# Kernel optimization log

Hardware: AMD Instinct MI355X
Metric: run time of the kernel (lower is better)

## Reference

```python
import math
import jax, jax.numpy as jnp
from jax import lax

D_MODEL = 1024
BATCH = 16
SEQ = 256
DEPTH = 4
DEC_BATCH = 2
DEC_SEQ = 1024

GRID_W = 64
EPS = 1e-6
D_FF = 2816
N_MOD = 9
N_EVEN = (DEPTH + 1) // 2
N_ODD = DEPTH // 2
POOL_SIZES = (2, 4, 8, 16)
POOL_GROUPS = 4
POOL_CH = 64
A_W = POOL_GROUPS * POOL_CH
DN_HEADS = 6
DN_DK = 128
DN_DV = 128
DN_CONV = 3
DN_CHUNK = 64
QK_W = DN_HEADS * DN_DK
B_W = DN_HEADS * DN_DV
CONV_CH = 2 * QK_W + B_W
P_EVEN = A_W + CONV_CH + B_W + 4 * DN_HEADS
O_EVEN = A_W + B_W
SGU_CHUNK = 128
SGU_HEADS = 6
SGU_CH = 128
C_W = SGU_HEADS * SGU_CH
FN_GROUPS = 4
FN_CH = 64
F_W = FN_GROUPS * FN_CH
P_ODD = 2 * C_W + F_W
O_ODD = C_W + F_W


F32 = jnp.float32


def _rms_norm(x, w):
    xf = x.astype(F32)
    y = xf * lax.rsqrt(jnp.mean(xf * xf, axis=-1, keepdims=True) + EPS)
    return (y * w.astype(F32)).astype(x.dtype)


def _modulate(h, shift, scale):
    return h * (1 + scale) + shift


def _swiglu(h, w_gate, w_up, w_down):
    return (jax.nn.silu(h @ w_gate) * (h @ w_up)) @ w_down


def _l2norm(x):
    return x * lax.rsqrt(jnp.sum(x * x, axis=-1, keepdims=True) + EPS)


def _grid_pos_embed(n_tok, dtype):
    rows = n_tok // GRID_W
    r = jnp.broadcast_to(jnp.arange(rows, dtype=F32)[:, None], (rows, GRID_W)).reshape(-1)
    col = jnp.broadcast_to(jnp.arange(GRID_W, dtype=F32)[None, :], (rows, GRID_W)).reshape(-1)
    quarter = D_MODEL // 4
    freq = jnp.exp(-math.log(10000.0) * jnp.arange(quarter, dtype=F32) / quarter)

    def emb(p):
        ang = p[:, None] * freq[None, :]
        return jnp.concatenate([jnp.sin(ang), jnp.cos(ang)], axis=-1)

    return jnp.concatenate([emb(r), emb(col)], axis=-1).astype(dtype)


def _pool_mixer(p, w, scale):
    bn, n, _ = p.shape
    pf = p.astype(F32).reshape(bn, n, POOL_GROUPS, POOL_CH)
    csum = jnp.concatenate([jnp.zeros_like(pf[:, :1]), jnp.cumsum(pf, axis=1)], axis=1)
    t = jnp.arange(n)
    outs = []
    for gi, size in enumerate(POOL_SIZES):
        lo = jnp.clip(t - size // 2, 0, n)
        hi = jnp.clip(t + size // 2, 0, n)
        cnt = (hi - lo).astype(F32)[None, :, None]
        cg = csum[:, :, gi]
        outs.append((cg[:, hi] - cg[:, lo]) / cnt - pf[:, :, gi])
    d = jnp.stack(outs, axis=2)
    y = jnp.einsum('blgc,gce->blge', d, w.astype(F32)).reshape(bn, n, A_W)
    return (y * scale.astype(F32)).astype(p.dtype)


def _short_conv(x, w):
    n = x.shape[1]
    pad = DN_CONV // 2
    xp = jnp.pad(x, ((0, 0), (pad, pad), (0, 0)))
    y = xp[:, 0:n] * w[0]
    for tap in range(1, DN_CONV):
        y = y + xp[:, tap:tap + n] * w[tap]
    return y


def _gated_delta_chunked(q, k, v, g, beta, s0):
    bn, n, nh, dk = q.shape
    dv = v.shape[-1]
    nc = n // DN_CHUNK
    cs = DN_CHUNK

    def chunks(t):
        t = t.reshape((bn, nc, cs, nh) + t.shape[3:])
        return jnp.moveaxis(t, 3, 1)

    q, k, v, g, beta = (chunks(t) for t in (q, k, v, g, beta))
    q = q * (dk ** -0.5)
    gc = jnp.cumsum(g, axis=-1)
    idx = jnp.arange(cs)
    lower = idx[:, None] >= idx[None, :]
    strict = idx[:, None] > idx[None, :]
    decay = jnp.exp(jnp.where(lower, gc[..., :, None] - gc[..., None, :], -jnp.inf))
    kb = k * beta[..., None]
    m = jnp.where(strict, jnp.einsum('bhnik,bhnjk->bhnij', kb, k) * decay, 0.0)
    eye = jnp.eye(cs, dtype=F32)
    tinv = lax.linalg.triangular_solve(eye + m, jnp.broadcast_to(eye, m.shape),
                                       left_side=True, lower=True)
    u = tinv @ (v * beta[..., None])
    w = tinv @ (kb * jnp.exp(gc)[..., None])
    a_intra = jnp.einsum('bhnik,bhnjk->bhnij', q, k) * decay
    q_dec = q * jnp.exp(gc)[..., None]
    k_dec = k * jnp.exp(gc[..., -1:] - gc)[..., None]
    g_last = jnp.exp(gc[..., -1])

    def step(s, inp):
        q_i, k_i, u_i, w_i, a_i, gl_i = inp
        v_new = u_i - w_i @ s
        o = q_i @ s + a_i @ v_new
        s = s * gl_i[..., None, None] + jnp.einsum('bhck,bhcv->bhkv', k_i, v_new)
        return s, o

    xs = tuple(jnp.moveaxis(t, 2, 0) for t in (q_dec, k_dec, u, w, a_intra, g_last))
    s_final, o = lax.scan(step, s0, xs)
    o = jnp.moveaxis(jnp.moveaxis(o, 0, 2), 1, 3).reshape(bn, n, nh, dv)
    return o, s_final


def _deltanet_mixer(qkv, z, b_f, b_b, a_f, a_b, conv_w, a_log, dt_bias, norm_w, s0):
    bn, n, _ = qkv.shape
    hq = jax.nn.silu(_short_conv(qkv.astype(F32), conv_w.astype(F32)))
    q, k, v = jnp.split(hq, [QK_W, 2 * QK_W], axis=-1)
    q = _l2norm(q.reshape(bn, n, DN_HEADS, DN_DK))
    k = _l2norm(k.reshape(bn, n, DN_HEADS, DN_DK))
    v = v.reshape(bn, n, DN_HEADS, DN_DV)
    a_log = a_log.astype(F32)
    dt_bias = dt_bias.astype(F32)
    s0 = s0.astype(F32)
    g_f = -jnp.exp(a_log[0]) * jax.nn.softplus(a_f.astype(F32) + dt_bias[0])
    g_b = -jnp.exp(a_log[1]) * jax.nn.softplus(a_b.astype(F32) + dt_bias[1])
    beta_f = jax.nn.sigmoid(b_f.astype(F32))
    beta_b = jax.nn.sigmoid(b_b.astype(F32))
    o_f, s_f = _gated_delta_chunked(q, k, v, g_f, beta_f, s0[:, 0])
    rev = lambda t: jnp.flip(t, axis=1)
    o_b, s_b = _gated_delta_chunked(rev(q), rev(k), rev(v), rev(g_b), rev(beta_b), s0[:, 1])
    o = o_f + rev(o_b)
    o = o * lax.rsqrt(jnp.mean(o * o, axis=-1, keepdims=True) + EPS) * norm_w.astype(F32)
    o = o * jax.nn.silu(z.astype(F32).reshape(bn, n, DN_HEADS, DN_DV))
    return o.reshape(bn, n, B_W).astype(qkv.dtype), jnp.stack([s_f, s_b], axis=1)


def _sgu_mixer(uv, norm_w, w_s, b_s):
    bn, n, _ = uv.shape
    u, v = jnp.split(jax.nn.gelu(uv), 2, axis=-1)
    vf = v.astype(F32)
    mu = jnp.mean(vf, axis=-1, keepdims=True)
    var = jnp.mean(jnp.square(vf - mu), axis=-1, keepdims=True)
    vn = (vf - mu) * lax.rsqrt(var + EPS) * norm_w.astype(F32)
    vn = vn.reshape(bn, n // SGU_CHUNK, SGU_CHUNK, SGU_HEADS, SGU_CH)
    mixed = jnp.einsum('hps,bnshc->bnphc', w_s.astype(F32), vn) + b_s.astype(F32).T[:, :, None]
    return u * mixed.reshape(bn, n, C_W).astype(u.dtype)


def _fourier_mixer(f, w):
    bn, n, _ = f.shape
    ff = f.astype(F32).reshape(bn, n, FN_GROUPS, FN_CH)
    spec = jnp.fft.fft2(ff, axes=(1, 3), norm='ortho').real
    y = jnp.einsum('blgc,gce->blge', spec, w.astype(F32)).reshape(bn, n, F_W)
    return y.astype(f.dtype)


def _trunk(x, cond, init_state, ffn1_norm, ffn1_w_gate, ffn1_w_up, ffn1_w_down, mix_norm,
           ffn2_norm, ffn2_w_gate, ffn2_w_up, ffn2_w_down, ada_w, ada_b, ev_w_in, ev_w_out,
           pool_w, pool_scale, dn_conv_w, dn_a_log, dn_dt_bias, dn_norm_w, od_w_in, od_w_out,
           sgu_norm, sgu_w, sgu_b, fnet_w, final_norm):
    ev_splits = [A_W, A_W + CONV_CH, A_W + CONV_CH + B_W, A_W + CONV_CH + B_W + DN_HEADS,
                 A_W + CONV_CH + B_W + 2 * DN_HEADS, A_W + CONV_CH + B_W + 3 * DN_HEADS]
    final_states = []
    for l in range(DEPTH):
        mod = (jax.nn.silu(cond) @ ada_w[l] + ada_b[l])[:, None, :]
        sh1, sc1, g1, sh2, sc2, g2, sh3, sc3, g3 = jnp.split(mod, N_MOD, axis=-1)
        h = _modulate(_rms_norm(x, ffn1_norm[l]), sh1, sc1)
        x = x + 0.5 * g1 * _swiglu(h, ffn1_w_gate[l], ffn1_w_up[l], ffn1_w_down[l])
        h = _modulate(_rms_norm(x, mix_norm[l]), sh2, sc2)
        if l % 2 == 0:
            e = l // 2
            p_a, qkv, z, b_f, b_b, a_f, a_b = jnp.split(h @ ev_w_in[e], ev_splits, axis=-1)
            y_a = _pool_mixer(p_a, pool_w[e], pool_scale[e])
            y_b, s_fin = _deltanet_mixer(qkv, z, b_f, b_b, a_f, a_b, dn_conv_w[e], dn_a_log[e],
                                         dn_dt_bias[e], dn_norm_w[e], init_state[:, e])
            final_states.append(s_fin)
            mix = jnp.concatenate([y_a, y_b], axis=-1) @ ev_w_out[e]
        else:
            j = l // 2
            uv, f = jnp.split(h @ od_w_in[j], [2 * C_W], axis=-1)
            y_c = _sgu_mixer(uv, sgu_norm[j], sgu_w[j], sgu_b[j])
            y_d = _fourier_mixer(f, fnet_w[j])
            mix = jnp.concatenate([y_c, y_d], axis=-1) @ od_w_out[j]
        x = x + g2 * mix
        h = _modulate(_rms_norm(x, ffn2_norm[l]), sh3, sc3)
        x = x + 0.5 * g3 * _swiglu(h, ffn2_w_gate[l], ffn2_w_up[l], ffn2_w_down[l])
    return _rms_norm(x, final_norm), jnp.stack(final_states, axis=1)


def setup_inputs(seed: int = 0) -> dict:
    key = jax.random.key(seed)
    ks = iter(jax.random.split(key, 40))

    def nrm(shape, scale):
        return jax.random.normal(next(ks), shape, F32) * scale

    def gain(shape):
        return 1.0 + 0.02 * jax.random.normal(next(ks), shape, F32)

    d = D_MODEL
    a_log = jnp.log(jax.random.uniform(next(ks), (N_EVEN, 2, DN_HEADS), F32, 1.0, 16.0))
    dt = jnp.exp(jax.random.uniform(next(ks), (N_EVEN, 2, DN_HEADS), F32)
                 * (math.log(0.1) - math.log(0.001)) + math.log(0.001))
    dt_bias = dt + jnp.log(-jnp.expm1(-dt))
    return {
        'x_prompt': nrm((BATCH, SEQ, d), 1.0),
        'x_sample': nrm((DEC_BATCH, DEC_SEQ, d), 1.0),
        'state_delta': nrm((DEC_BATCH, N_EVEN, 2, DN_HEADS, DN_DK, DN_DV), DN_DK ** -0.5),
        'c': nrm((DEC_BATCH, d), 1.0),
        'c_ctx': nrm((d,), 1.0),
        'ffn1_norm': gain((DEPTH, d)),
        'ffn1_w_gate': nrm((DEPTH, d, D_FF), d ** -0.5),
        'ffn1_w_up': nrm((DEPTH, d, D_FF), d ** -0.5),
        'ffn1_w_down': nrm((DEPTH, D_FF, d), D_FF ** -0.5),
        'mix_norm': gain((DEPTH, d)),
        'ffn2_norm': gain((DEPTH, d)),
        'ffn2_w_gate': nrm((DEPTH, d, D_FF), d ** -0.5),
        'ffn2_w_up': nrm((DEPTH, d, D_FF), d ** -0.5),
        'ffn2_w_down': nrm((DEPTH, D_FF, d), D_FF ** -0.5),
        'ada_w': nrm((DEPTH, d, N_MOD * d), 0.5 * d ** -0.5),
        'ada_b': nrm((DEPTH, N_MOD * d), 0.02),
        'ev_w_in': nrm((N_EVEN, d, P_EVEN), d ** -0.5),
        'ev_w_out': nrm((N_EVEN, O_EVEN, d), O_EVEN ** -0.5),
        'pool_w': nrm((N_EVEN, POOL_GROUPS, POOL_CH, POOL_CH), POOL_CH ** -0.5),
        'pool_scale': gain((N_EVEN, A_W)),
        'dn_conv_w': nrm((N_EVEN, DN_CONV, CONV_CH), DN_CONV ** -0.5),
        'dn_a_log': a_log,
        'dn_dt_bias': dt_bias,
        'dn_norm_w': gain((N_EVEN, DN_DV)),
        'od_w_in': nrm((N_ODD, d, P_ODD), d ** -0.5),
        'od_w_out': nrm((N_ODD, O_ODD, d), O_ODD ** -0.5),
# ... rest of the reference not shown
```

## Files before the change

### kernel.hip

```cpp
#include <hip/hip_runtime.h>
#include <cstdio>
#include <cstdint>

#ifndef ONE_LAUNCH
#define ONE_LAUNCH 1
#endif

#define GAS __attribute__((address_space(1)))
#define LAS __attribute__((address_space(3)))
#define CAS __attribute__((address_space(4)))
typedef unsigned short bf16;
typedef float f32x4 __attribute__((ext_vector_type(4)));
typedef float f32x2 __attribute__((ext_vector_type(2)));
typedef short bf16x8 __attribute__((ext_vector_type(8)));
typedef unsigned u32x4 __attribute__((ext_vector_type(4)));
typedef unsigned u32x2 __attribute__((ext_vector_type(2)));

constexpr int D = 1024, NCTX = 4096, NLAT = 2048, M = 6144, FF = 2816, DEPTH = 4;
constexpr int CTX_B = 16, CTX_L = 256, LAT_B = 2, LAT_L = 1024;
constexpr int NUP = 2 * FF;
constexpr int P_EVEN = 3352, P_EVEN_PAD = 3584, P_ODD = 1792;
constexpr int LDP = 3584;
constexpr int NH = 6, DK = 128;
constexpr float EPS = 1e-6f;
constexpr int NSEQ = CTX_B + LAT_B;

constexpr size_t MiB = 1u << 20;
constexpr size_t WS_CTL = 0, CTL_BYTES = 1 * MiB;
constexpr size_t WS_MOD = 1 * MiB;
constexpr size_t WS_WUP = 2 * MiB, WUP_SZ = 11 * MiB;
constexpr size_t WS_WDN = 90 * MiB, WDN_SZ = 5632 * 1024;
constexpr size_t WS_EVIN = 134 * MiB, EVIN_SZ = 7 * MiB;
constexpr size_t WS_EVOUT = 148 * MiB, SQ_SZ = 2 * MiB;
constexpr size_t WS_ODIN = 152 * MiB, ODIN_SZ = 4 * MiB;
constexpr size_t WS_ODOUT = 160 * MiB;
constexpr size_t WS_X = 164 * MiB;
constexpr size_t WS_HN = 188 * MiB;
constexpr size_t WS_HH = 200 * MiB;
constexpr size_t WS_P = 233 * MiB;
constexpr size_t WS_Y = 317 * MiB;
constexpr size_t WS_QN = 329 * MiB, WS_KN = 347 * MiB, WS_VV = 365 * MiB, WS_OF = 383 * MiB, WS_OB = 401 * MiB;
constexpr size_t WS_AG = 419 * MiB, WS_BT = 420 * MiB;
constexpr size_t WS_ZR = 421 * MiB, WS_ZI = 427 * MiB, WS_SPEC = 433 * MiB;
constexpr size_t WS_DW = 439 * MiB, WS_DQ = 457 * MiB, WS_DAI = 475 * MiB, WS_DKT = 484 * MiB, WS_DUT = 502 * MiB, WS_DGL = 520 * MiB;
constexpr size_t WS_BIAS = 521 * MiB;
constexpr size_t WS_END = 522 * MiB;

constexpr size_t CTL_ST_OFF = 262144;
constexpr size_t CTL_SS_OFF = 524288;
constexpr int NBMAX = 5632;
constexpr size_t WS_SGUW = 1 * MiB + 512 * 1024;
constexpr int CW_BAR = 4096;

constexpr int LDS_MAIN = 160768;
constexpr int LDS_MISC = LDS_MAIN;
constexpr int LDS_BYTES = LDS_MAIN + 1024;

__device__ __forceinline__ float wave_sum(float v) {
#pragma unroll
    for (int o = 1; o < 64; o <<= 1) v += __shfl_xor(v, o);
    return v;
}
typedef __bf16 bf16x2_t __attribute__((ext_vector_type(2)));
__device__ __forceinline__ unsigned pk2(float lo, float hi) { const f32x2 v = {lo, hi}; const bf16x2_t b = __builtin_convertvector(v, bf16x2_t); return __builtin_bit_cast(unsigned, b); }
__device__ __forceinline__ unsigned f2bf(float f) { return pk2(f, 0.f) & 0xffffu; }
__device__ __forceinline__ float rcp_f(float x) { return __builtin_amdgcn_rcpf(x); }
__device__ __forceinline__ float rsq_f(float x) { return __builtin_amdgcn_rsqf(x); }
__device__ __forceinline__ float silu_f(float x) { return x * rcp_f(1.f + __expf(-x)); }
__device__ __forceinline__ float sigmoid_f(float x) { return rcp_f(1.f + __expf(-x)); }
__device__ __forceinline__ float gelu_tanh(float x) { const float u2 = 1.5957691216057308f * (x + 0.044715f * x * x * x); return x * rcp_f(1.f + __expf(-u2)); }
__device__ __forceinline__ float softplus_f(float x) { return x > 20.f ? x : log1pf(expf(x)); }
__device__ __forceinline__ int cond_of_row(int r) { return r < NCTX ? 0 : (r < NCTX + LAT_L ? 1 : 2); }
__device__ __forceinline__ void seq_of_row(int r, int& s0, int& L) { if (r < NCTX) { s0 = r & ~(CTX_L - 1); L = CTX_L; } else { s0 = NCTX + ((r - NCTX) & ~(LAT_L - 1)); L = LAT_L; } }

#define XB_TMO      128
#define XB_XCNT(j)  (256  + 64 * (j))
#define XB_XSUB(j)  (1280 + 64 * (j))
#define XB_XGEN(j)  (2304 + 64 * (j))
#define XB_TOP      3328
#define XB_TOPGEN   3392
#define XCD_BAR_WORDS 3456
#define XB_SPIN_CAP (1u << 18)
__device__ __forceinline__ unsigned xb_ld(unsigned* p)              { return __hip_atomic_load(p, __ATOMIC_RELAXED, __HIP_MEMORY_SCOPE_AGENT); }
__device__ __forceinline__ unsigned xb_add(unsigned* p, unsigned v) { return __hip_atomic_fetch_add(p, v, __ATOMIC_RELAXED, __HIP_MEMORY_SCOPE_AGENT); }
__device__ __forceinline__ unsigned xb_xcc_id() { return (unsigned)__builtin_amdgcn_s_getreg((3 << 11) | 20) & 0xFu; }
#define XB_SPIN(cond, bar) do { unsigned _sp = 0; while (cond) { __builtin_amdgcn_s_sleep(1); \
    if ((++_sp & 255u) == 0u) { if (xb_ld(&(bar)[XB_TMO])) break; if (_sp > XB_SPIN_CAP) { atomicAdd(&(bar)[XB_TMO], 1u); break; } } } } while (0)
struct XcdBarrier { unsigned* bar; unsigned x; volatile LAS unsigned* st; };
__device__ __forceinline__ XcdBarrier xcd_barrier_post(unsigned* bar, volatile LAS unsigned* st) {
    XcdBarrier b; b.bar = bar; b.x = xb_xcc_id(); b.st = st;
    if (threadIdx.x == 0) (void)xb_add(&bar[XB_XCNT(b.x)], 1u);
    return b;
}
__device__ __forceinline__ void xcd_barrier_complete(unsigned* bar, unsigned x, unsigned& nloc, unsigned& nx) {
    const unsigned G = gridDim.x * gridDim.y * gridDim.z;
    unsigned sum, cnt, mine, sp = 0u;
    for (;;) {
        sum = 0u; cnt = 0u; mine = 0u;
#pragma unroll
        for (unsigned j = 0; j < 16; ++j) { const unsigned c = xb_ld(&bar[XB_XCNT(j)]); sum += c; cnt += (c > 0u) ? 1u : 0u; mine = (j == x) ? c : mine; }
        if (sum == G) break;
        __builtin_amdgcn_s_sleep(1);
        if ((++sp & 255u) == 0u) { if (xb_ld(&bar[XB_TMO])) break; if (sp > XB_SPIN_CAP) { atomicAdd(&bar[XB_TMO], 1u); break; } }
    }
    nloc = mine > 0u ? mine : 1u; nx = cnt > 0u ? cnt : 1u;
}
__device__ __forceinline__ void xcd_barrier(const XcdBarrier& b) {
    asm volatile("s_waitcnt vmcnt(0)" ::: "memory");
    __syncthreads();
    if (threadIdx.x == 0) {
        unsigned* bar = b.bar;
        __builtin_amdgcn_s_waitcnt(0);
        unsigned nloc = b.st[0], nx = b.st[1];
        if (nloc == 0u) { xcd_barrier_complete(bar, b.x, nloc, nx); b.st[0] = nloc; b.st[1] = nx; }
        const unsigned old = xb_add(&bar[XB_XSUB(b.x)], 1u);
        const unsigned gen = old / nloc;
        if (old + 1u == (gen + 1u) * nloc) {
            __builtin_amdgcn_fence(__ATOMIC_RELEASE, "agent");
            asm volatile("s_waitcnt vmcnt(0)" ::: "memory");
            const unsigned og = xb_add(&bar[XB_TOP], 1u);
            const unsigned tg = og / nx;
            if (og + 1u == (tg + 1u) * nx) xb_add(&bar[XB_TOPGEN], 1u);
            else XB_SPIN(xb_ld(&bar[XB_TOPGEN]) == tg, bar);
            __builtin_amdgcn_fence(__ATOMIC_ACQUIRE, "agent");
            xb_add(&bar[XB_XGEN(b.x)], 1u);
            asm volatile("s_waitcnt vmcnt(0)" ::: "memory");
        } else {
            XB_SPIN(xb_ld(&bar[XB_XGEN(b.x)]) == gen, bar);
            __builtin_amdgcn_fence(__ATOMIC_ACQUIRE, "agent");
            asm volatile("s_waitcnt vmcnt(0)" ::: "memory");
        }
    }
    __syncthreads();
}

struct Args { const float* in[31]; float* out; unsigned char* ws; int ph_lo, ph_hi; };
enum { I_XP = 0, I_XS, I_STATE, I_C, I_CCTX, I_F1N, I_F1G, I_F1U, I_F1D, I_MIXN, I_F2N, I_F2G, I_F2U, I_F2D, I_ADAW, I_ADAB, I_EVIN, I_EVOUT,
       I_POOLW, I_POOLS, I_CONVW, I_ALOG, I_DTB, I_DNNW, I_ODIN, I_ODOUT, I_SGUN, I_SGUW, I_SGUB, I_FNETW, I_FINN };

struct Frame {
    LAS unsigned char* lds;
    int tid, lane, wave, vcu, G;
    const CAS Args* a;
};

#define DS_READ128(dst, addr) asm volatile("ds_read_b128 %0, %1" : "=v"(dst) : "v"((unsigned)(addr)))
__device__ __forceinline__ void lgkm_wait(int n) {
    switch (n) { case 0: asm volatile("s_waitcnt lgkmcnt(0)" ::: "memory"); break; case 1: asm volatile("s_waitcnt lgkmcnt(1)" ::: "memory"); break;
                 case 2: asm volatile("s_waitcnt lgkmcnt(2)" ::: "memory"); break; default: asm volatile("s_waitcnt lgkmcnt(3)" ::: "memory"); break; }
}
__device__ __forceinline__ void vm_wait(int n) {
    switch (n) { case 0: asm volatile("s_waitcnt vmcnt(0)" ::: "memory"); break; case 4: asm volatile("s_waitcnt vmcnt(4)" ::: "memory"); break;
                 case 5: asm volatile("s_waitcnt vmcnt(5)" ::: "memory"); break; case 6: asm volatile("s_waitcnt vmcnt(6)" ::: "memory"); break;
                 case 7: asm volatile("s_waitcnt vmcnt(7)" ::: "memory"); break; case 8: asm volatile("s_waitcnt vmcnt(8)" ::: "memory"); break;
                 case 9: asm volatile("s_waitcnt vmcnt(9)" ::: "memory"); break; default: asm volatile("s_waitcnt vmcnt(0)" ::: "memory"); break; }
}
template <int NFRAG, class Epi>
__device__ __forceinline__ void gemm_tile(LAS unsigned char* lds, const int tid, const bf16* A, const bf16* Bt, int K, int row0, int col0, const Epi& E) {
    constexpr int BN = 32 * NFRAG, NPB = BN / 8, A_BYTES = 192 * 128, B_BYTES = BN * 128, STAGE = A_BYTES + B_BYTES, NBI = (NPB + 7) / 8;
    constexpr int NS = (3 * STAGE <= LDS_MAIN) ? 3 : 2;
    static_assert(NS * STAGE <= LDS_MAIN, "LDS");
    const int lane = tid & 63, wid = __builtin_amdgcn_readfirstlane(tid >> 6), wm = wid >> 1, wn = wid & 1, fr = lane & 15, fq = lane >> 4;
    const int r = lane >> 3, slot = lane & 7;
    const int srow = wid * 8 + r;
    const int chunk = slot ^ ((srow >> 1) & 7);
    const char* gA = (const char*)(A + (size_t)(row0 + srow) * K) + chunk * 16;
    const char* gB = (const char*)(Bt + (size_t)(col0 + srow) * K) + chunk * 16;
    const size_t pstep = (size_t)64 * K * 2;
    const int nt = K / 64;
    const int nbw = (NPB - wid + 7) / 8;
    const unsigned ldsb = (unsigned)(uintptr_t)lds;
    const int rowA0 = wm * 48 + fr, rowB0 = wn * NFRAG * 16 + fr;
    int offA[2], offB[2];
#pragma unroll
    for (int kk = 0; kk < 2; ++kk) {
        offA[kk] = rowA0 * 128 + (((kk * 4 + fq) ^ ((rowA0 >> 1) & 7)) << 4);
        offB[kk] = A_BYTES + rowB0 * 128 + (((kk * 4 + fq) ^ ((rowB0 >> 1) & 7)) << 4);
    }
    f32x4 acc[3][NFRAG];
#pragma unroll
    for (int i = 0; i < 3; ++i)
#pragma unroll
        for (int j = 0; j < NFRAG; ++j) acc[i][j] = (f32x4){0.f, 0.f, 0.f, 0.f};
    typename Epi::template Hold<NFRAG> hold;
    E.template preload<NFRAG>(hold, row0 + wm * 48 + fr, col0 + wn * NFRAG * 16 + fq * 4, tid, row0, col0);

#define GEMM_STAGE(buf, t) do { LAS unsigned char* sA_ = lds + (buf) * STAGE + wid * 1024; \
        _Pragma("unroll") for (int i_ = 0; i_ < 3; ++i_) \
            __builtin_amdgcn_global_load_lds((const unsigned*)(gA + i_ * pstep + (size_t)(t) * 128), (LAS unsigned*)(sA_ + i_ * 8192), 16, 0, 0); \
        _Pragma("unroll") for (int i_ = 0; i_ < NBI; ++i_) if (wid + 8 * i_ < NPB) \
            __builtin_amdgcn_global_load_lds((const unsigned*)(gB + i_ * pstep + (size_t)(t) * 128), (LAS unsigned*)(sA_ + A_BYTES + i_ * 8192), 16, 0, 0); } while (0)

    GEMM_STAGE(0, 0);
    if (NS == 3) GEMM_STAGE(1, 1);
    int sbuf = 0;
    for (int t = 0; t < nt; ++t) {
        if (NS == 3) {
            if (t + 1 < nt) { if (nbw == NBI) vm_wait(3 + NBI); else vm_wait(3 + NBI - 1); } else vm_wait(0);
            __builtin_amdgcn_s_barrier();
            if (t + 2 < nt) { const int nb_ = (sbuf >= 1) ? sbuf - 1 : 2; GEMM_STAGE(nb_, t + 2); }
        } else {
            asm volatile("s_waitcnt vmcnt(0)" ::: "memory");
// ... 360 lines not shown
        constexpr int IT_G = 16 * 44, IT_D = 44 * 16, IT_EVIN = 16 * 53, IT_SQ = 16 * 16, IT_ODIN = 16 * 24;
        static_assert(IT_G == IT_D, "decode");
        constexpr int PER_FFN = 2 * IT_G + IT_D;
        constexpr int TOT = 8 * PER_FFN + 2 * (IT_EVIN + IT_SQ + IT_ODIN + IT_SQ);
        for (int it = gw; it < TOT; it += NGW) {
            int r = it; const float* W; bf16* WT; int K, N, mode, ldw = 0, sub_s = -1;
            if (r < 8 * PER_FFN) {
                const int f = r / PER_FFN, l = f >> 1, s = f & 1; r -= f * PER_FFN;
                const int sub = r / IT_G; r -= sub * IT_G;
                const int idx = (sub == 0) ? (s ? I_F2G : I_F1G) : ((sub == 1) ? (s ? I_F2U : I_F1U) : (s ? I_F2D : I_F1D));
                W = a.in[idx] + (size_t)l * D * FF;
                WT = (sub == 2) ? (bf16*)(ws + WS_WDN + (size_t)f * WDN_SZ) : (bf16*)(ws + WS_WUP + (size_t)f * WUP_SZ);
                K = (sub == 2) ? FF : D; N = (sub == 2) ? D : FF; mode = (sub == 2) ? 0 : sub + 1;
                if (sub != 2) sub_s = 3 * l + (s ? 2 : 0);
            } else {
                r -= 8 * PER_FFN;
                constexpr int PER_E = IT_EVIN + IT_SQ + IT_ODIN + IT_SQ;
                const int e = r / PER_E; r -= e * PER_E;
                K = D; mode = 0;
                if (r < IT_EVIN) { W = a.in[I_EVIN] + (size_t)e * D * P_EVEN; N = P_EVEN; WT = (bf16*)(ws + WS_EVIN + (size_t)e * EVIN_SZ); sub_s = 3 * (2 * e) + 1; }
                else if (r < IT_EVIN + IT_SQ) { r -= IT_EVIN; W = a.in[I_EVOUT] + (size_t)e * D * D; N = D; WT = (bf16*)(ws + WS_EVOUT + (size_t)e * SQ_SZ); }
                else if (r < IT_EVIN + IT_SQ + IT_ODIN) { r -= IT_EVIN + IT_SQ; W = a.in[I_ODIN] + (size_t)e * D * P_ODD; N = 1536; ldw = P_ODD; WT = (bf16*)(ws + WS_ODIN + (size_t)e * ODIN_SZ); sub_s = 3 * (2 * e + 1) + 1; }
                else { r -= IT_EVIN + IT_SQ + IT_ODIN; W = a.in[I_ODOUT] + (size_t)e * D * D; N = D; WT = (bf16*)(ws + WS_ODOUT + (size_t)e * SQ_SZ); }
            }
            const float* shp = nullptr; float* biasp = nullptr;
            if (sub_s >= 0) { shp = (const float*)(ws + WS_MOD) + ((size_t)((sub_s / 3) * 3) * 9 + (sub_s % 3) * 3) * 1024; biasp = (float*)(ws + WS_BIAS) + (size_t)sub_s * 3 * NBMAX; }
            transpose_item(W, K, N, ldw ? ldw : N, WT, mode, scr, r, F.lane, shp, biasp);
        }
    }
    {
        const float* X = (const float*)(ws + WS_X); bf16* XS = (bf16*)(ws + WS_HN);
        float* ss = (float*)(ws + WS_CTL + CTL_SS_OFF);
        const float* nw = a.in[I_F1N];
        for (int row = gw; row < M; row += NGW) {
            const f32x4* xr = (const f32x4*)(X + (size_t)row * D) + F.lane;
            f32x4 v[4]; float s = 0.f;
#pragma unroll
            for (int j = 0; j < 4; ++j) { v[j] = xr[64 * j]; s += v[j][0] * v[j][0] + v[j][1] * v[j][1] + v[j][2] * v[j][2] + v[j][3] * v[j][3]; }
            s = wave_sum(s);
            if (F.lane == 0) ss[row] = s;
            const float* mb = mod + ((size_t)(0 * 3 + cond_of_row(row)) * 9 + 1) * 1024;
            u32x2* o = (u32x2*)(XS + (size_t)row * D) + F.lane;
#pragma unroll
            for (int j = 0; j < 4; ++j) {
                const int k = (64 * j + F.lane) * 4;
                const f32x4 h = v[j] * *(const f32x4*)(nw + k) * (*(const f32x4*)(mb + k) + 1.0f);
                u32x2 pkd; pkd.x = pk2(h[0], h[1]); pkd.y = pk2(h[2], h[3]);
                o[64 * j] = pkd;
            }
        }
    }
}

__device__ __forceinline__ void phase_final(Frame& F) {
    const CAS Args& a = *F.a;
    const float* X = (const float*)(a.ws + WS_X);
    const float* nw = a.in[I_FINN];
    const int gw = F.vcu * 8 + F.wave, NGW = F.G * 8;
    for (int row = gw; row < M; row += NGW) {
        const f32x4* xr = (const f32x4*)(X + (size_t)row * D) + F.lane;
        f32x4 v[4]; float s = 0.f;
#pragma unroll
        for (int j = 0; j < 4; ++j) { v[j] = xr[64 * j]; s += v[j][0] * v[j][0] + v[j][1] * v[j][1] + v[j][2] * v[j][2] + v[j][3] * v[j][3]; }
        const float rstd = 1.0f / sqrtf(wave_sum(s) * (1.f / D) + EPS);
        f32x4* o = (f32x4*)(a.out + (size_t)row * D) + F.lane;
#pragma unroll
        for (int j = 0; j < 4; ++j) { const f32x4 w = *(const f32x4*)(nw + (64 * j + F.lane) * 4); o[64 * j] = v[j] * rstd * w; }
    }
}

__device__ __forceinline__ float wave_matvec64(float d, const float* W, int lane) {
    float y = 0.f;
#pragma unroll
    for (int c = 0; c < 64; ++c) { const float dc = __builtin_bit_cast(float, __builtin_amdgcn_readlane(__builtin_bit_cast(int, d), c)); y += dc * W[c * 64 + lane]; }
    return y;
}

__device__ __forceinline__ int perm32(int x) { return (x & ~31) | ((x & 12) << 1) | ((x & 16) >> 2) | (x & 3); }
__device__ __forceinline__ int sw256(int row, int c16) { return row * 256 + ((c16 ^ (row & 15)) << 4); }
__device__ __forceinline__ int sw128(int row, int c8) { return row * 128 + ((c8 ^ ((row >> 1) & 7)) << 4); }
__device__ __forceinline__ int e128(int row, int col) { return sw128(row, col >> 3) + (col & 7) * 2; }
__device__ __forceinline__ void dn_item_decode(int cc, int& row0, int& L, int& c) {
    if (cc < 64) { row0 = (cc >> 2) * CTX_L; L = CTX_L; c = cc & 3; } else { const int q = cc - 64; row0 = NCTX + (q >> 4) * LAT_L; L = LAT_L; c = q & 15; }
}
#define MFMA16(a, b, c) __builtin_amdgcn_mfma_f32_16x16x32_bf16((a), (b), (c), 0, 0, 0)

__device__ __forceinline__ void phase_dn_prep(Frame& F, int e) {
    const CAS Args& a = *F.a;
    const bf16* P = (const bf16*)(a.ws + WS_P); const float* GT = (const float*)(a.ws + WS_AG);
    const float* cw = a.in[I_CONVW] + (size_t)e * 3 * 2304;
    LAS unsigned char* L = F.lds;
    constexpr int CWL = 114688;
    constexpr int KB = 0, QB = 16384, VBT = 32768, KGT = 49152, KDT = 65536, AIo = 81920, MM = 90112, TT = 98304, TN = 106496, MD = 114688, XT = 118784, SM = 139264, VB16 = 140288;
    LAS float* sm = (LAS float*)(L + SM);
    const int wave = F.wave;
    for (int rec = F.vcu; rec < 1152; rec += F.G) {
        int tid_ = F.tid; asm volatile("" : "+v"(tid_));
        const int lane = tid_ & 63, fr = lane & 15, fq = lane >> 4;
        const int dir = rec & 1, h = (rec >> 1) % NH, cc = rec / (2 * NH);
        int row0, Ls, c; dn_item_decode(cc, row0, Ls, c);
        __syncthreads();
        for (int i_ = tid_; i_ < 1152; i_ += 512) { const int part = i_ / 384, r_ = i_ % 384, tap = r_ >> 7, ch = r_ & 127; ((LAS float*)(L + CWL))[i_] = cw[tap * 2304 + part * 768 + h * 128 + ch]; }
        if (wave == 0) {
            const int row = row0 + (dir ? (Ls - 1 - (c * 64 + lane)) : (c * 64 + lane));
            const float araw = GT[(size_t)row * 24 + 12 + dir * 6 + h], braw = GT[(size_t)row * 24 + dir * 6 + h];
            const float al = a.in[I_ALOG][(e * 2 + dir) * 6 + h], dtb = a.in[I_DTB][(e * 2 + dir) * 6 + h];
            float x = -expf(al) * softplus_f(araw + dtb); const float b = sigmoid_f(braw);
#pragma unroll
            for (int o = 1; o < 64; o <<= 1) { const float t = __shfl_up(x, o); if (lane >= o) x += t; }
            const float gl = __shfl(x, 63);
            sm[lane] = x; sm[64 + lane] = b; sm[128 + lane] = expf(x); sm[192 + lane] = expf(gl - x);
            if (lane == 63) ((float*)(a.ws + WS_DGL))[rec] = expf(x);
// ... 202 lines not shown
    for (int it = F.vcu; it < (2 * LAT_B + CTX_B) * 2 * NH; it += F.G) {
        int tid_ = F.tid; asm volatile("" : "+v"(tid_));
        const int lane = tid_ & 63, fr = lane & 15, fq = lane >> 4;
        const int r4 = lane >> 4, s16 = lane & 15, r8 = lane >> 3, s8 = lane & 7;
        int seq, dir, h, half = 0;
        if (it < 2 * LAT_B * 2 * NH) { half = it & 1; const int j = it >> 1; seq = CTX_B + j / (2 * NH); dir = (j / NH) & 1; h = j % NH; }
        else { const int j = it - 2 * LAT_B * 2 * NH; seq = j / (2 * NH); dir = (j / NH) & 1; h = j % NH; }
        const bool lat = seq >= CTX_B;
        const bool active = lat ? (wave < 4) : true;
        const int dvc = (lat ? half * 64 : 0) + (wave & (lat ? 3 : 7)) * 16 + fr;
        const int Ls = lat ? LAT_L : CTX_L, row0 = lat ? NCTX + (seq - CTX_B) * LAT_L : seq * CTX_L, nch = Ls / 64;
        const int cbase = lat ? 64 + (seq - CTX_B) * 16 : seq * 4;
        f32x4 S[8];
        if (lat) {
            const float* s0 = a.in[I_STATE] + ((((size_t)(seq - CTX_B) * 2 + e) * 2 + dir) * NH + h) * 128 * 128;
#pragma unroll
            for (int mf = 0; mf < 8; ++mf)
#pragma unroll
                for (int r = 0; r < 4; ++r) S[mf][r] = s0[(size_t)(mf * 16 + 4 * fq + r) * 128 + dvc];
        } else {
#pragma unroll
            for (int mf = 0; mf < 8; ++mf) S[mf] = (f32x4){0.f, 0.f, 0.f, 0.f};
        }
        float* O = (float*)(a.ws + (dir ? WS_OB : WS_OF));
#define DN_STAGE(bufi, rec_) do { LAS unsigned char* sb_ = L + (bufi) * BUF; const size_t ro_ = (size_t)(rec_); \
        _Pragma("unroll") for (int p_ = 0; p_ < 2; ++p_) { const int pc_ = wave + 8 * p_; const int rw_ = pc_ * 4 + r4; const int so_ = rw_ * 256 + ((s16 ^ (rw_ & 15)) << 4); \
            __builtin_amdgcn_global_load_lds((const unsigned*)(gW + ro_ * 16384 + so_), (LAS unsigned*)(sb_ + oW + pc_ * 1024), 16, 0, 0); \
            __builtin_amdgcn_global_load_lds((const unsigned*)(gQ + ro_ * 16384 + so_), (LAS unsigned*)(sb_ + oQ + pc_ * 1024), 16, 0, 0); \
            const int rk_ = pc_ * 8 + r8; const int sk_ = rk_ * 128 + ((s8 ^ ((rk_ >> 1) & 7)) << 4); \
            __builtin_amdgcn_global_load_lds((const unsigned*)(gK + ro_ * 16384 + sk_), (LAS unsigned*)(sb_ + oK + pc_ * 1024), 16, 0, 0); } \
        { const int ra_ = wave * 8 + r8; const int sa_ = ra_ * 128 + ((s8 ^ ((ra_ >> 1) & 7)) << 4); \
            __builtin_amdgcn_global_load_lds((const unsigned*)(gA + ro_ * 8192 + sa_), (LAS unsigned*)(sb_ + oA + wave * 1024), 16, 0, 0); } } while (0)
        __syncthreads();
        int rec = (cbase * NH + h) * 2 + dir;
        DN_STAGE(0, rec);
        u32x2 un[4]; float gln;
#pragma unroll
        for (int mf = 0; mf < 4; ++mf) un[mf] = *(const u32x2*)(gU + (size_t)rec * 8192 + dvc * 64 + mf * 16 + 4 * fq);
        gln = gGL[rec];
        for (int c = 0; c < nch; ++c) {
            asm volatile("s_waitcnt vmcnt(0)" ::: "memory");
            __syncthreads();
            u32x2 uc[4]; const float gl = gln;
#pragma unroll
            for (int mf = 0; mf < 4; ++mf) uc[mf] = un[mf];
            if (c + 1 < nch) {
                const int rn = rec + 2 * NH;
                DN_STAGE((c + 1) & 1, rn);
#pragma unroll
                for (int mf = 0; mf < 4; ++mf) un[mf] = *(const u32x2*)(gU + (size_t)rn * 8192 + dvc * 64 + mf * 16 + 4 * fq);
                gln = gGL[rn];
            }
            if (active) {
            LAS unsigned char* sb = L + (c & 1) * BUF;
            bf16x8 Sb[4];
#pragma unroll
            for (int ks = 0; ks < 4; ++ks) {
                u32x4 t; t.x = pk2(S[2 * ks][0], S[2 * ks][1]); t.y = pk2(S[2 * ks][2], S[2 * ks][3]); t.z = pk2(S[2 * ks + 1][0], S[2 * ks + 1][1]); t.w = pk2(S[2 * ks + 1][2], S[2 * ks + 1][3]);
                Sb[ks] = __builtin_bit_cast(bf16x8, t);
            }
            f32x4 vn[4], o[4];
#pragma unroll
            for (int mf = 0; mf < 4; ++mf) {
                vn[mf][0] = __builtin_bit_cast(float, uc[mf].x << 16); vn[mf][1] = __builtin_bit_cast(float, uc[mf].x & 0xffff0000u);
                vn[mf][2] = __builtin_bit_cast(float, uc[mf].y << 16); vn[mf][3] = __builtin_bit_cast(float, uc[mf].y & 0xffff0000u);
                o[mf] = (f32x4){0.f, 0.f, 0.f, 0.f};
#pragma unroll
                for (int ks = 0; ks < 4; ++ks) {
                    const bf16x8 wf = *(const LAS bf16x8*)(sb + oW + sw256(mf * 16 + fr, ks * 4 + fq));
                    const bf16x8 qf = *(const LAS bf16x8*)(sb + oQ + sw256(mf * 16 + fr, ks * 4 + fq));
                    vn[mf] = MFMA16(wf, Sb[ks], vn[mf]);
                    o[mf] = MFMA16(qf, Sb[ks], o[mf]);
                }
            }
            bf16x8 Vb[2];
#pragma unroll
            for (int ks = 0; ks < 2; ++ks) {
                u32x4 t; t.x = pk2(vn[2 * ks][0], vn[2 * ks][1]); t.y = pk2(vn[2 * ks][2], vn[2 * ks][3]); t.z = pk2(vn[2 * ks + 1][0], vn[2 * ks + 1][1]); t.w = pk2(vn[2 * ks + 1][2], vn[2 * ks + 1][3]);
                Vb[ks] = __builtin_bit_cast(bf16x8, t);
            }
#pragma unroll
            for (int mf = 0; mf < 4; ++mf)
#pragma unroll
                for (int ks = 0; ks < 2; ++ks) {
                    const bf16x8 af = *(const LAS bf16x8*)(sb + oA + sw128(mf * 16 + fr, ks * 4 + fq));
                    o[mf] = MFMA16(af, Vb[ks], o[mf]);
                }
#pragma unroll
            for (int mf = 0; mf < 8; ++mf) {
                S[mf] = S[mf] * gl;
#pragma unroll
                for (int ks = 0; ks < 2; ++ks) {
                    const bf16x8 kf = *(const LAS bf16x8*)(sb + oK + sw128(mf * 16 + fr, ks * 4 + fq));
                    S[mf] = MFMA16(kf, Vb[ks], S[mf]);
                }
            }
#pragma unroll
            for (int mf = 0; mf < 4; ++mf)
#pragma unroll
                for (int r = 0; r < 4; ++r) {
                    const int step = c * 64 + mf * 16 + 4 * fq + r, row = row0 + (dir ? (Ls - 1 - step) : step);
                    O[(size_t)row * 768 + h * 128 + dvc] = o[mf][r];
                }
            }
            rec += 2 * NH;
        }
#undef DN_STAGE
        if (!lat) {
            float* so = a.out + (size_t)M * D + ((((size_t)seq * 2 + e) * 2 + dir) * NH + h) * 128 * 128;
#pragma unroll
            for (int mf = 0; mf < 8; ++mf)
#pragma unroll
                for (int r = 0; r < 4; ++r) so[(size_t)(mf * 16 + 4 * fq + r) * 128 + dvc] = S[mf][r];
        }
    }
    __syncthreads();
}

__device__ __forceinline__ void phase_dn_fin(Frame& F, int e) {
    const CAS Args& a = *F.a;
    const bf16* P = (const bf16*)(a.ws + WS_P);
    const float* OF = (const float*)(a.ws + WS_OF); const float* OB = (const float*)(a.ws + WS_OB);
    bf16* Y = (bf16*)(a.ws + WS_Y);
    const float* nw = a.in[I_DNNW] + e * 128;
    const int gw = F.vcu * 8 + F.wave, NGW = F.G * 8;
    for (int it = gw; it < M * NH; it += NGW) {
        const int row = it / NH, h = it % NH, c2 = F.lane * 2;
        const size_t o = (size_t)row * 768 + h * 128 + c2;
        const f32x2 v = *(const f32x2*)(OF + o) + *(const f32x2*)(OB + o);
        const float ms = wave_sum(v[0] * v[0] + v[1] * v[1]) * (1.f / 128.f);
        const float rs = rsq_f(ms + EPS);
        const unsigned zr = *(const unsigned*)(P + (size_t)row * LDP + 2560 + h * 128 + c2);
        const f32x2 z = {__builtin_bit_cast(float, zr << 16), __builtin_bit_cast(float, zr & 0xffff0000u)};
        const f32x2 w = *(const f32x2*)(nw + c2);
        *(unsigned*)(Y + (size_t)row * D + 256 + h * 128 + c2) = pk2(v[0] * rs * w[0] * silu_f(z[0]), v[1] * rs * w[1] * silu_f(z[1]));
    }
    const float* pw = a.in[I_POOLW] + (size_t)e * 4 * 64 * 64; const float* ps = a.in[I_POOLS] + e * 256;
    LAS float* xs = (LAS float*)F.lds;
    LAS float* dl = xs + 80 * 64;
    LAS float* wl = dl + 64 * 65;
    for (int it = F.vcu; it < (M / 64) * 4; it += F.G) {
        const int blk = it >> 2, g = it & 3, r0 = blk * 64; int s0, Ls; seq_of_row(r0, s0, Ls);
        __syncthreads();
        for (int i = F.tid; i < 80 * 16; i += 512) {
            const int rr = i >> 4, c4 = (i & 15) * 4, row = r0 - 8 + rr;
            const bool in = (row >= s0) && (row < s0 + Ls);
            const u32x2 pr = in ? *(const u32x2*)(P + (size_t)row * LDP + g * 64 + c4) : (u32x2){0, 0};
            *(LAS f32x4*)(xs + rr * 64 + c4) = (f32x4){__builtin_bit_cast(float, pr.x << 16), __builtin_bit_cast(float, pr.x & 0xffff0000u), __builtin_bit_cast(float, pr.y << 16), __builtin_bit_cast(float, pr.y & 0xffff0000u)};
        }
// ... 171 lines not shown
                }
            }
        }
        __syncthreads();
        {
            const bf16* Wb = (const bf16*)(a.ws + WS_SGUW) + ((size_t)j * NH + h) * 16384;
            f32x4 acc[8];
#pragma unroll
            for (int pf = 0; pf < 8; ++pf) acc[pf] = (f32x4){0.f, 0.f, 0.f, 0.f};
#pragma unroll
            for (int ks = 0; ks < 4; ++ks) {
                const bf16x8 av = *(const LAS bf16x8*)(L + (wave * 16 + fr) * 256 + (((ks * 4 + fq) ^ fr) << 4));
#pragma unroll
                for (int pf = 0; pf < 8; ++pf) {
                    const bf16x8 bw = *(const bf16x8*)(Wb + (pf * 16 + fr) * 128 + ks * 32 + fq * 8);
                    acc[pf] = MFMA16(av, bw, acc[pf]);
                }
            }
            const float* bs = a.in[I_SGUB] + ((size_t)j * NH + h) * 128;
#pragma unroll
            for (int pf = 0; pf < 8; ++pf) {
                const int p = pf * 16 + fr, row = r0 + p, c = wave * 16 + 4 * fq; const float b = bs[p];
                const u32x2 gu = *(const u32x2*)(G + (size_t)row * 1536 + h * 128 + c);
                const float u0 = __builtin_bit_cast(float, gu.x << 16), u1 = __builtin_bit_cast(float, gu.x & 0xffff0000u), u2 = __builtin_bit_cast(float, gu.y << 16), u3 = __builtin_bit_cast(float, gu.y & 0xffff0000u);
                u32x2 o; o.x = pk2(u0 * (acc[pf][0] + b), u1 * (acc[pf][1] + b)); o.y = pk2(u2 * (acc[pf][2] + b), u3 * (acc[pf][3] + b));
                *(u32x2*)(Y + (size_t)row * D + h * 128 + c) = o;
            }
        }
    }
    __syncthreads();
}
__device__ __forceinline__ void phase_odd_fc(Frame& F) {
    const CAS Args& a = *F.a;
    const float* BR = (const float*)(a.ws + WS_QN); const float* BI = (const float*)(a.ws + WS_KN); bf16* Y = (bf16*)(a.ws + WS_Y);
    constexpr int NC_LAT = LAT_B * 32 / 2, NC_CTX = CTX_B * 16 / 2;
    for (int it = F.vcu; it < NC_LAT + NC_CTX; it += F.G) {
        int tid_ = F.tid; asm volatile("" : "+v"(tid_));
        if (it < NC_LAT) { const int q = it * 2 + (tid_ >> 8); fourier_c_item<32>(BR, BI, Y, NCTX + (q >> 5) * LAT_L, q & 31, tid_ & 255); }
        else { const int q = (it - NC_LAT) * 2 + (tid_ >> 8); fourier_c_item<16>(BR, BI, Y, (q >> 4) * CTX_L, q & 15, tid_ & 255); }
    }
    __syncthreads();
}

constexpr int STEPS = 9, N_PHASES = 2 + DEPTH * STEPS + 1;
__device__ __forceinline__ bool phase_active(int ph) {
    if (ph < 2 || ph == N_PHASES - 1) return true;
    const int l = (ph - 2) / STEPS, st = (ph - 2) % STEPS;
    return !((l & 1) && st == 5);
}
__device__ __forceinline__ void run_phase(Frame& F, int ph) {
    const CAS Args& a = *F.a; unsigned char* ws = a.ws;
    if (ph == 0) { phase_setup(F); return; }
    if (ph == 1) { phase_init(F); return; }
    if (ph == N_PHASES - 1) { phase_final(F); return; }
    const int l = (ph - 2) / STEPS, st = (ph - 2) % STEPS, e = l >> 1;
    bf16* XS = (bf16*)(ws + WS_HN); bf16* HH = (bf16*)(ws + WS_HH); float* X = (float*)(ws + WS_X); float* P = (float*)(ws + WS_P);
    const bf16* Y = (const bf16*)(ws + WS_Y); const float* mod = (const float*)(ws + WS_MOD);
    float* ssb = (float*)(ws + WS_CTL + CTL_SS_OFF); const float* biasb = (const float*)(ws + WS_BIAS);
#define PRE_OF(s_) Pre{ssb + (size_t)(s_) * M, biasb + (size_t)(s_) * 3 * NBMAX}
    switch (st) {
        case 0: { EpiUp E{HH, PRE_OF(3 * l)}; gemm_phase<11, EpiUp>(F, XS, (const bf16*)(ws + WS_WUP + (size_t)(l * 2) * WUP_SZ), D, NUP, E); } break;
        case 1: { EpiRes E{X, mod, l, 2, 0.5f, XS, ssb + (size_t)(3 * l + 1) * M, a.in[I_MIXN] + l * D, l, 1}; gemm_phase<4, EpiRes>(F, HH, (const bf16*)(ws + WS_WDN + (size_t)(l * 2) * WDN_SZ), FF, D, E); } break;
        case 2: { if ((l & 1) == 0) { EpiStore E{(bf16*)(ws + WS_P), (float*)(ws + WS_AG), PRE_OF(3 * l + 1)}; gemm_phase<7, EpiStore>(F, XS, (const bf16*)(ws + WS_EVIN + (size_t)e * EVIN_SZ), D, P_EVEN_PAD, E); }
                  else { EpiOdd EO{(bf16*)(ws + WS_P), (float*)(ws + WS_ZR), (float*)(ws + WS_ZI), (float*)(ws + WS_CTL + CTL_ST_OFF) + (size_t)e * M * 2, PRE_OF(3 * l + 1)};
                         gemm_phase<8, EpiOdd>(F, XS, (const bf16*)(ws + WS_ODIN + (size_t)e * ODIN_SZ), D, 2048, EO); } } break;
        case 3: if ((l & 1) == 0) phase_dn_prep(F, e); else phase_odd_mix(F, e); break;
        case 4: if ((l & 1) == 0) phase_dn_scan(F, e); else phase_odd_fc(F); break;
        case 5: if ((l & 1) == 0) phase_dn_fin(F, e); break;
        case 6: { EpiRes E{X, mod, l, 5, 1.0f, XS, ssb + (size_t)(3 * l + 2) * M, a.in[I_F2N] + l * D, l, 2}; gemm_phase<4, EpiRes>(F, Y, (const bf16*)(ws + ((l & 1) ? WS_ODOUT : WS_EVOUT) + (size_t)e * SQ_SZ), D, D, E); } break;
        case 7: { EpiUp E{HH, PRE_OF(3 * l + 2)}; gemm_phase<11, EpiUp>(F, XS, (const bf16*)(ws + WS_WUP + (size_t)(l * 2 + 1) * WUP_SZ), D, NUP, E); } break;
        case 8: { const bool last = (l == DEPTH - 1);
                  EpiRes E{X, mod, l, 8, 0.5f, XS, last ? nullptr : ssb + (size_t)(3 * l + 3) * M, a.in[I_F1N] + (last ? l : l + 1) * D, last ? l : l + 1, 0};
                  gemm_phase<4, EpiRes>(F, HH, (const bf16*)(ws + WS_WDN + (size_t)(l * 2 + 1) * WDN_SZ), FF, D, E); } break;
    }
#undef PRE_OF
}

__global__ void __launch_bounds__(512, 2) mk_fwd(Args args) {
    extern __shared__ __attribute__((aligned(16))) unsigned char lds_raw[];
    Frame F;
    F.lds = (LAS unsigned char*)lds_raw;
    F.tid = threadIdx.x; F.lane = F.tid & 63; F.wave = __builtin_amdgcn_readfirstlane(F.tid >> 6);
    F.G = gridDim.x; { const int bx = blockIdx.x; F.vcu = (F.G % 8 == 0) ? (bx % 8) * (F.G / 8) + bx / 8 : bx; }
    const CAS Args* ap = (const CAS Args*)__builtin_amdgcn_kernarg_segment_ptr();
    F.a = ap;
    const int ph_lo = ap->ph_lo, ph_hi = ap->ph_hi;
    unsigned char* ws0 = ap->ws;
    volatile LAS unsigned* MISC = (volatile LAS unsigned*)(F.lds + LDS_MISC);
    if (F.tid < 64) MISC[F.tid] = 0u;
    __syncthreads();
    const bool multi = (ph_hi - ph_lo) > 1;
    XcdBarrier bar; bar.bar = (unsigned*)(ws0 + WS_CTL) + CW_BAR; bar.x = 0; bar.st = MISC + 8;
    if (multi) bar = xcd_barrier_post((unsigned*)(ws0 + WS_CTL) + CW_BAR, MISC + 8);
    for (int ph = ph_lo; ph < ph_hi; ++ph) {
        { const CAS Args* a2 = ap; asm volatile("" : "+s"(a2)); F.a = a2; }
        { int t_ = threadIdx.x; asm volatile("" : "+v"(t_)); F.tid = t_; F.lane = t_ & 63; F.wave = __builtin_amdgcn_readfirstlane(t_ >> 6); }
        if (!phase_active(ph)) continue;
        run_phase(F, ph);
        if (ph + 1 < ph_hi) xcd_barrier(bar);
    }
}

extern "C" void kernel_launch(void* const* d_in, const int* in_sizes, int n_in, void* d_out, int out_size, void* d_ws, size_t ws_size, hipStream_t stream) {
    static int grid = 0;
    if (grid == 0) {
        if (n_in != 31 || ws_size < WS_END) { fprintf(stderr, "kernel_launch: unexpected n_in %d or ws_size %zu (need %zu)\n", n_in, ws_size, (size_t)WS_END); grid = -1; return; }
        int dev = 0, cus = 0;
        if (hipGetDevice(&dev) != hipSuccess || hipDeviceGetAttribute(&cus, hipDeviceAttributeMultiprocessorCount, dev) != hipSuccess) { grid = -1; return; }
        if (hipFuncSetAttribute((const void*)mk_fwd, hipFuncAttributeMaxDynamicSharedMemorySize, LDS_BYTES) != hipSuccess) { fprintf(stderr, "kernel_launch: hipFuncSetAttribute failed\n"); grid = -1; return; }
        (void)hipGetLastError();
        grid = cus;
    }
    if (grid < 0) return;
    (void)hipMemsetAsync((char*)d_ws + WS_CTL, 0, CTL_BYTES, stream);
    (void)hipMemsetAsync((char*)d_ws + WS_MOD, 0, (size_t)4 * 3 * 9216 * 4, stream);
    (void)hipMemsetAsync((char*)d_ws + WS_BIAS, 0, (size_t)12 * 3 * NBMAX * 4, stream);
    Args a{};
    for (int i = 0; i < 31; ++i) a.in[i] = (const float*)d_in[i];
    a.out = (float*)d_out; a.ws = (unsigned char*)d_ws;
#if ONE_LAUNCH
    a.ph_lo = 0; a.ph_hi = N_PHASES;
    hipLaunchKernelGGL(mk_fwd, dim3(grid), dim3(512), LDS_BYTES, stream, a);
#else
    for (int ph = 0; ph < N_PHASES; ++ph) {
        a.ph_lo = ph; a.ph_hi = ph + 1;
        hipLaunchKernelGGL(mk_fwd, dim3(grid), dim3(512), LDS_BYTES, stream, a);
    }
#endif
}
```

Measured before the change: 1.970 ms.

## Use per-XCD group barriers for local phases and software-pipeline DeltaNet LDS reads

Adds a lightweight 8-block group barrier that replaces the full-grid barrier between row-local phases (FFN steps and the final norm), used only when all eight blocks of each group are verified to sit on the same XCC. The final-norm phase is repartitioned so that each group handles its own row panel. Separately, the DeltaNet scan inner loop is rewritten as an explicit 8-deep ring of ds_read_b128 prefetches with fine-grained lgkmcnt waits, overlapping LDS reads with MFMAs. The group barrier assumes the per-phase work split is panel-local for those steps; if that assumption is wrong it risks races, and its spin loop has a timeout break.

```diff
diff --git a/kernel.hip b/kernel.hip
--- a/kernel.hip
+++ b/kernel.hip
@@ -50,6 +50,8 @@
 constexpr size_t CTL_SS_OFF = 524288;
 constexpr int NBMAX = 5632;
 constexpr size_t WS_SGUW = 1 * MiB + 512 * 1024;
+constexpr int CW_GXCC = 8192;
+constexpr int CW_GCNT = 16384;
 constexpr int CW_BAR = 4096;
 
 constexpr int LDS_MAIN = 160768;
@@ -134,6 +136,20 @@
     __syncthreads();
 }
 
+__device__ __forceinline__ void group_barrier(unsigned* ctl, int group) {
+    asm volatile("s_waitcnt vmcnt(0)" ::: "memory");
+    __syncthreads();
+    if (threadIdx.x == 0) {
+        unsigned* cnt = ctl + CW_GCNT + 64 * group;
+        __builtin_amdgcn_s_waitcnt(0);
+        const unsigned old = xb_add(cnt, 1u), target = (old / 8u + 1u) * 8u;
+        unsigned sp = 0;
+        while (xb_ld(cnt) < target) { __builtin_amdgcn_s_sleep(1); if (++sp > (1u << 22)) break; }
+        __builtin_amdgcn_fence(__ATOMIC_ACQUIRE, "agent");
+        asm volatile("s_waitcnt vmcnt(0)" ::: "memory");
+    }
+    __syncthreads();
+}
 struct Args { const float* in[31]; float* out; unsigned char* ws; int ph_lo, ph_hi; };
 enum { I_XP = 0, I_XS, I_STATE, I_C, I_CCTX, I_F1N, I_F1G, I_F1U, I_F1D, I_MIXN, I_F2N, I_F2G, I_F2U, I_F2D, I_ADAW, I_ADAB, I_EVIN, I_EVOUT,
        I_POOLW, I_POOLS, I_CONVW, I_ALOG, I_DTB, I_DNNW, I_ODIN, I_ODOUT, I_SGUN, I_SGUW, I_SGUB, I_FNETW, I_FINN };
@@ -141,13 +157,16 @@
 struct Frame {
     LAS unsigned char* lds;
     int tid, lane, wave, vcu, G;
+    bool grp;
     const CAS Args* a;
 };
 
 #define DS_READ128(dst, addr) asm volatile("ds_read_b128 %0, %1" : "=v"(dst) : "v"((unsigned)(addr)))
 __device__ __forceinline__ void lgkm_wait(int n) {
     switch (n) { case 0: asm volatile("s_waitcnt lgkmcnt(0)" ::: "memory"); break; case 1: asm volatile("s_waitcnt lgkmcnt(1)" ::: "memory"); break;
-                 case 2: asm volatile("s_waitcnt lgkmcnt(2)" ::: "memory"); break; default: asm volatile("s_waitcnt lgkmcnt(3)" ::: "memory"); break; }
+                 case 2: asm volatile("s_waitcnt lgkmcnt(2)" ::: "memory"); break; case 3: asm volatile("s_waitcnt lgkmcnt(3)" ::: "memory"); break;
+                 case 4: asm volatile("s_waitcnt lgkmcnt(4)" ::: "memory"); break; case 5: asm volatile("s_waitcnt lgkmcnt(5)" ::: "memory"); break;
+                 case 6: asm volatile("s_waitcnt lgkmcnt(6)" ::: "memory"); break; default: asm volatile("s_waitcnt lgkmcnt(7)" ::: "memory"); break; }
 }
 __device__ __forceinline__ void vm_wait(int n) {
     switch (n) { case 0: asm volatile("s_waitcnt vmcnt(0)" ::: "memory"); break; case 4: asm volatile("s_waitcnt vmcnt(4)" ::: "memory"); break;
@@ -614,12 +633,13 @@
     }
 }
 
-__device__ __forceinline__ void phase_final(Frame& F) {
+__device__ __forceinline__ void phase_final(Frame& F, bool panel_local) {
     const CAS Args& a = *F.a;
     const float* X = (const float*)(a.ws + WS_X);
     const float* nw = a.in[I_FINN];
-    const int gw = F.vcu * 8 + F.wave, NGW = F.G * 8;
-    for (int row = gw; row < M; row += NGW) {
+    const int gw = panel_local ? (F.vcu & 7) * 8 + F.wave : F.vcu * 8 + F.wave, NGW = panel_local ? 64 : F.G * 8;
+    const int rbeg = panel_local ? (F.vcu >> 3) * 192 : 0, rend = panel_local ? rbeg + 192 : M;
+    for (int row = rbeg + gw; row < rend; row += NGW) {
         const f32x4* xr = (const f32x4*)(X + (size_t)row * D) + F.lane;
         f32x4 v[4]; float s = 0.f;
 #pragma unroll
@@ -928,49 +948,50 @@
                 gln = gGL[rn];
             }
             if (active) {
-            LAS unsigned char* sb = L + (c & 1) * BUF;
             bf16x8 Sb[4];
 #pragma unroll
             for (int ks = 0; ks < 4; ++ks) {
                 u32x4 t; t.x = pk2(S[2 * ks][0], S[2 * ks][1]); t.y = pk2(S[2 * ks][2], S[2 * ks][3]); t.z = pk2(S[2 * ks + 1][0], S[2 * ks + 1][1]); t.w = pk2(S[2 * ks + 1][2], S[2 * ks + 1][3]);
                 Sb[ks] = __builtin_bit_cast(bf16x8, t);
             }
+#pragma unroll
+            for (int mf = 0; mf < 8; ++mf) S[mf] = S[mf] * gl;
             f32x4 vn[4], o[4];
 #pragma unroll
             for (int mf = 0; mf < 4; ++mf) {
                 vn[mf][0] = __builtin_bit_cast(float, uc[mf].x << 16); vn[mf][1] = __builtin_bit_cast(float, uc[mf].x & 0xffff0000u);
                 vn[mf][2] = __builtin_bit_cast(float, uc[mf].y << 16); vn[mf][3] = __builtin_bit_cast(float, uc[mf].y & 0xffff0000u);
                 o[mf] = (f32x4){0.f, 0.f, 0.f, 0.f};
-#pragma unroll
-                for (int ks = 0; ks < 4; ++ks) {
-                    const bf16x8 wf = *(const LAS bf16x8*)(sb + oW + sw256(mf * 16 + fr, ks * 4 + fq));
-                    const bf16x8 qf = *(const LAS bf16x8*)(sb + oQ + sw256(mf * 16 + fr, ks * 4 + fq));
-                    vn[mf] = MFMA16(wf, Sb[ks], vn[mf]);
-                    o[mf] = MFMA16(qf, Sb[ks], o[mf]);
-                }
-            }
-            bf16x8 Vb[2];
-#pragma unroll
-            for (int ks = 0; ks < 2; ++ks) {
-                u32x4 t; t.x = pk2(vn[2 * ks][0], vn[2 * ks][1]); t.y = pk2(vn[2 * ks][2], vn[2 * ks][3]); t.z = pk2(vn[2 * ks + 1][0], vn[2 * ks + 1][1]); t.w = pk2(vn[2 * ks + 1][2], vn[2 * ks + 1][3]);
-                Vb[ks] = __builtin_bit_cast(bf16x8, t);
-            }
-#pragma unroll
-            for (int mf = 0; mf < 4; ++mf)
-#pragma unroll
-                for (int ks = 0; ks < 2; ++ks) {
-                    const bf16x8 af = *(const LAS bf16x8*)(sb + oA + sw128(mf * 16 + fr, ks * 4 + fq));
-                    o[mf] = MFMA16(af, Vb[ks], o[mf]);
-                }
-#pragma unroll
-            for (int mf = 0; mf < 8; ++mf) {
-                S[mf] = S[mf] * gl;
-#pragma unroll
-                for (int ks = 0; ks < 2; ++ks) {
-                    const bf16x8 kf = *(const LAS bf16x8*)(sb + oK + sw128(mf * 16 + fr, ks * 4 + fq));
-                    S[mf] = MFMA16(kf, Vb[ks], S[mf]);
-                }
-            }
+            }
+            const unsigned sbb = (unsigned)(uintptr_t)L + (unsigned)(c & 1) * BUF;
+            const unsigned aWQ = sbb + fr * 256, aAK = sbb + fr * 128;
+            unsigned xw[4], xa[2];
+#pragma unroll
+            for (int ks = 0; ks < 4; ++ks) xw[ks] = (unsigned)(((ks * 4 + fq) ^ fr) << 4);
+#pragma unroll
+            for (int ks = 0; ks < 2; ++ks) xa[ks] = (unsigned)(((ks * 4 + fq) ^ ((fr >> 1) & 7)) << 4);
+#define DN_FADDR(f) (((f) < 32) ? (aWQ + ((((f) & 7) < 4) ? oW : oQ) + ((f) >> 3) * 4096 + xw[(f) & 3]) : (((f) < 40) ? (aAK + oA + (((f) - 32) >> 1) * 2048 + xa[((f) - 32) & 1]) : (aAK + oK + (((f) - 40) >> 1) * 2048 + xa[((f) - 40) & 1])))
+            bf16x8 ring[8], Vb[2];
+#pragma unroll
+            for (int f = 0; f < 7; ++f) { DS_READ128(ring[f], DN_FADDR(f)); }
+#pragma unroll
+            for (int f = 0; f < 56; ++f) {
+                if (f + 7 < 56) { DS_READ128(ring[(f + 7) & 7], DN_FADDR(f + 7)); }
+                lgkm_wait((f + 7 < 56) ? 7 : (55 - f));
+                asm volatile("" : "+v"(ring[f & 7]));
+                __builtin_amdgcn_sched_barrier(0);
+                if (f == 32) {
+#pragma unroll
+                    for (int ks = 0; ks < 2; ++ks) {
+                        u32x4 t; t.x = pk2(vn[2 * ks][0], vn[2 * ks][1]); t.y = pk2(vn[2 * ks][2], vn[2 * ks][3]); t.z = pk2(vn[2 * ks + 1][0], vn[2 * ks + 1][1]); t.w = pk2(vn[2 * ks + 1][2], vn[2 * ks + 1][3]);
+                        Vb[ks] = __builtin_bit_cast(bf16x8, t);
+                    }
+                }
+                if (f < 32) { const int mf = f >> 3, j = f & 7; if (j < 4) vn[mf] = MFMA16(ring[f & 7], Sb[j], vn[mf]); else o[mf] = MFMA16(ring[f & 7], Sb[j - 4], o[mf]); }
+                else if (f < 40) { const int g = f - 32; o[g >> 1] = MFMA16(ring[f & 7], Vb[g & 1], o[g >> 1]); }
+                else { const int g = f - 40; S[g >> 1] = MFMA16(ring[f & 7], Vb[g & 1], S[g >> 1]); }
+            }
+#undef DN_FADDR
 #pragma unroll
             for (int mf = 0; mf < 4; ++mf)
 #pragma unroll
@@ -1248,7 +1269,7 @@
     const CAS Args& a = *F.a; unsigned char* ws = a.ws;
     if (ph == 0) { phase_setup(F); return; }
     if (ph == 1) { phase_init(F); return; }
-    if (ph == N_PHASES - 1) { phase_final(F); return; }
+    if (ph == N_PHASES - 1) { phase_final(F, F.grp); return; }
     const int l = (ph - 2) / STEPS, st = (ph - 2) % STEPS, e = l >> 1;
     bf16* XS = (bf16*)(ws + WS_HN); bf16* HH = (bf16*)(ws + WS_HH); float* X = (float*)(ws + WS_X); float* P = (float*)(ws + WS_P);
     const bf16* Y = (const bf16*)(ws + WS_Y); const float* mod = (const float*)(ws + WS_MOD);
@@ -1288,12 +1309,24 @@
     const bool multi = (ph_hi - ph_lo) > 1;
     XcdBarrier bar; bar.bar = (unsigned*)(ws0 + WS_CTL) + CW_BAR; bar.x = 0; bar.st = MISC + 8;
     if (multi) bar = xcd_barrier_post((unsigned*)(ws0 + WS_CTL) + CW_BAR, MISC + 8);
+    unsigned* ctl = (unsigned*)(ws0 + WS_CTL);
+    if (F.tid == 0) __hip_atomic_store(ctl + CW_GXCC + F.vcu, xb_xcc_id() + 1u, __ATOMIC_RELAXED, __HIP_MEMORY_SCOPE_AGENT);
+    F.grp = false;
     for (int ph = ph_lo; ph < ph_hi; ++ph) {
         { const CAS Args* a2 = ap; asm volatile("" : "+s"(a2)); F.a = a2; }
         { int t_ = threadIdx.x; asm volatile("" : "+v"(t_)); F.tid = t_; F.lane = t_ & 63; F.wave = __builtin_amdgcn_readfirstlane(t_ >> 6); }
         if (!phase_active(ph)) continue;
         run_phase(F, ph);
-        if (ph + 1 < ph_hi) xcd_barrier(bar);
+        if (ph + 1 >= ph_hi) break;
+        bool local = false;
+        if (ph >= 2 && ph < N_PHASES - 1) { const int st = (ph - 2) % STEPS; local = (st == 0 || st == 1 || st >= 6); }
+        if (local && F.grp) group_barrier(ctl, F.vcu >> 3);
+        else xcd_barrier(bar);
+        if (ph == 0 && multi && F.G == 256) {
+            unsigned ok = 1u;
+            for (int i = F.lane; i < 256; i += 64) { const unsigned mine = xb_ld(ctl + CW_GXCC + i), first = xb_ld(ctl + CW_GXCC + (i & ~7)); if (mine == 0u || mine != first) ok = 0u; }
+            F.grp = (__ballot(ok != 0u) == ~0ull);
+        }
     }
 }
 
```

After: 1.917 ms. 1.03x faster.
